# Performance work log

Hardware: AMD Instinct MI355X
Metric: run time of the kernel (lower is better)

The kernel has to match this reference:

```python
"""Hybrid decoder block: parallel RG-LRU + S5 token mixers with sigmoid-gated merge, post-LN DeepNorm residuals, squared-ReLU MLP.

Inputs: x (BATCH, SEQ, D_MODEL) float32 plus per-layer parameters stacked on a leading DEPTH axis.
Output: (BATCH, SEQ, D_MODEL).

Per layer:
  z = x @ W_in, split into [rglru_x | rglru_gate | ssm_u | gate_A | gate_B]
  y_A = (RG-LRU(conv4(rglru_x)) * gelu(rglru_gate)) @ W_A
  y_B = GLU(gelu(S5(ssm_u)))                       -> D_MODEL
  x   = LN(alpha * x + (sigmoid(gate_A) * y_A + sigmoid(gate_B) * y_B) @ W_out)
  x   = LN(alpha * x + relu(x @ W_up + b_up)^2 @ W_down + b_down)
"""
import math
import jax, jax.numpy as jnp
from jax import lax

D_MODEL = 2048
BATCH = 2
SEQ = 8192
DEPTH = 1

D_RNN = D_MODEL
RG_HEADS = 16
RG_HEAD_DIM = D_RNN // RG_HEADS
CONV_WIDTH = 4
RG_C = 8.0
D_SSM = D_MODEL // 2
SSM_GROUP = 16
SSM_GROUPS = D_SSM // SSM_GROUP
SSM_STATE = 64
D_FF = 4 * D_MODEL
D_IN = 2 * D_RNN + D_SSM + 2 * D_MODEL
LN_EPS = 1e-5


def _layernorm(x, g, b):
    xf = x.astype(jnp.float32)
    mu = jnp.mean(xf, axis=-1, keepdims=True)
    var = jnp.mean(jnp.square(xf - mu), axis=-1, keepdims=True)
    y = (xf - mu) * lax.rsqrt(var + LN_EPS)
    return (y * g.astype(jnp.float32) + b.astype(jnp.float32)).astype(x.dtype)


def _real_linear_scan(a, b):
    def combine(c1, c2):
        a1, b1 = c1
        a2, b2 = c2
        return a1 * a2, a2 * b1 + b2
    _, h = lax.associative_scan(combine, (a, b), axis=1)
    return h


def _complex_linear_scan(a_re, a_im, b_re, b_im):
    def combine(c1, c2):
        a1r, a1i, b1r, b1i = c1
        a2r, a2i, b2r, b2i = c2
        ar = a2r * a1r - a2i * a1i
        ai = a2r * a1i + a2i * a1r
        br = a2r * b1r - a2i * b1i + b2r
        bi = a2r * b1i + a2i * b1r + b2i
        return ar, ai, br, bi
    _, _, h_re, h_im = lax.associative_scan(combine, (a_re, a_im, b_re, b_im), axis=1)
    return h_re, h_im


def _causal_depthwise_conv(x, w, bias):
    c = x.shape[-1]
    y = lax.conv_general_dilated(
        x, w[:, None, :].astype(x.dtype), window_strides=(1,),
        padding=[(CONV_WIDTH - 1, 0)], dimension_numbers=("NWC", "WIO", "NWC"),
        feature_group_count=c)
    return y + bias


def _rglru_branch(xr, gate, conv_w, conv_b, wa, ba, wx, bx, lam, w_a_out):
    bsz, s, _ = xr.shape
    xc = _causal_depthwise_conv(xr, conv_w, conv_b)
    xh = xc.reshape(bsz, s, RG_HEADS, RG_HEAD_DIM)
    r = jax.nn.sigmoid(jnp.einsum("bshi,hij->bshj", xh, wa) + ba).reshape(bsz, s, D_RNN)
    i = jax.nn.sigmoid(jnp.einsum("bshi,hij->bshj", xh, wx) + bx).reshape(bsz, s, D_RNN)
    log_a = (-RG_C * r.astype(jnp.float32)) * jax.nn.softplus(-lam.astype(jnp.float32))
    a = jnp.exp(log_a)
    mult = jnp.sqrt(-jnp.expm1(2.0 * log_a))
    b = mult * (i.astype(jnp.float32) * xc.astype(jnp.float32))
    h = _real_linear_scan(a, b).astype(xr.dtype)
    return (h * jax.nn.gelu(gate)) @ w_a_out


def _s5_branch(u, a_re, a_im, log_dt, b_re, b_im, c_re, c_im, d, glu_w, glu_v):
    bsz, s, _ = u.shape
    uf = u.astype(jnp.float32).reshape(bsz, s, SSM_GROUPS, SSM_GROUP)
    dt = jnp.exp(log_dt.astype(jnp.float32))[:, None]
    lr = jnp.minimum(a_re.astype(jnp.float32), -1e-4)
    li = a_im.astype(jnp.float32)
    mag = jnp.exp(lr * dt)
    lbr = mag * jnp.cos(li * dt)
    lbi = mag * jnp.sin(li * dt)
    zr, zi = lbr - 1.0, lbi
    den = lr * lr + li * li
    fr = (zr * lr + zi * li) / den
    fi = (zi * lr - zr * li) / den
    br32, bi32 = b_re.astype(jnp.float32), b_im.astype(jnp.float32)
    bbr = fr[..., None] * br32 - fi[..., None] * bi32
    bbi = fr[..., None] * bi32 + fi[..., None] * br32
    bu_re = jnp.einsum("bsgh,gph->bsgp", uf, bbr)
    bu_im = jnp.einsum("bsgh,gph->bsgp", uf, bbi)
    shp = (1, s, SSM_GROUPS, SSM_STATE)
    h_re, h_im = _complex_linear_scan(jnp.broadcast_to(lbr, shp), jnp.broadcast_to(lbi, shp),
                                      bu_re, bu_im)
    y = (jnp.einsum("bsgp,ghp->bsgh", h_re, c_re.astype(jnp.float32))
         - jnp.einsum("bsgp,ghp->bsgh", h_im, c_im.astype(jnp.float32))
         + d.astype(jnp.float32) * uf)
    y = jax.nn.gelu(y.reshape(bsz, s, D_SSM)).astype(u.dtype)
    return (y @ glu_w) * jax.nn.sigmoid(y @ glu_v)


def setup_inputs(seed: int = 0) -> dict:
    key = jax.random.key(seed)
    ks = jax.random.split(key, 32)
    L = DEPTH
    beta = (8.0 * DEPTH) ** -0.25

    def nrm(k, shape, scale):
        return jax.random.normal(k, shape, jnp.float32) * scale

    x = nrm(ks[0], (BATCH, SEQ, D_MODEL), 1.0)
    w_in = nrm(ks[1], (L, D_MODEL, D_IN), D_MODEL ** -0.5)
    conv_w = nrm(ks[2], (L, CONV_WIDTH, D_RNN), CONV_WIDTH ** -0.5)
    conv_b = nrm(ks[3], (L, D_RNN), 0.01)
    rg_wa = nrm(ks[4], (L, RG_HEADS, RG_HEAD_DIM, RG_HEAD_DIM), RG_HEAD_DIM ** -0.5)
    rg_ba = nrm(ks[5], (L, RG_HEADS, RG_HEAD_DIM), 0.01)
    rg_wx = nrm(ks[6], (L, RG_HEADS, RG_HEAD_DIM, RG_HEAD_DIM), RG_HEAD_DIM ** -0.5)
    rg_bx = nrm(ks[7], (L, RG_HEADS, RG_HEAD_DIM), 0.01)
    a_c = jax.random.uniform(ks[8], (L, D_RNN), jnp.float32, 0.9, 0.999)
    a0 = a_c ** (1.0 / RG_C)
    rg_lambda = jnp.log(a0) - jnp.log1p(-a0)
    w_a_out = nrm(ks[9], (L, D_RNN, D_MODEL), D_RNN ** -0.5)
    n = jnp.arange(SSM_STATE, dtype=jnp.float32)
    ssm_a_re = -0.5 + nrm(ks[10], (L, SSM_GROUPS, SSM_STATE), 0.01)
    ssm_a_im = math.pi * n + nrm(ks[11], (L, SSM_GROUPS, SSM_STATE), 0.01)
    ssm_log_dt = jax.random.uniform(ks[12], (L, SSM_GROUPS), jnp.float32,
                                    math.log(1e-3), math.log(1e-1))
    ssm_b_re = nrm(ks[13], (L, SSM_GROUPS, SSM_STATE, SSM_GROUP), (2.0 * SSM_GROUP) ** -0.5)
    ssm_b_im = nrm(ks[14], (L, SSM_GROUPS, SSM_STATE, SSM_GROUP), (2.0 * SSM_GROUP) ** -0.5)
    ssm_c_re = nrm(ks[15], (L, SSM_GROUPS, SSM_GROUP, SSM_STATE), (0.5 * SSM_STATE) ** -0.5)
    ssm_c_im = nrm(ks[16], (L, SSM_GROUPS, SSM_GROUP, SSM_STATE), (0.5 * SSM_STATE) ** -0.5)
    ssm_d = nrm(ks[17], (L, SSM_GROUPS, SSM_GROUP), 1.0)
    glu_w = nrm(ks[18], (L, D_SSM, D_MODEL), D_SSM ** -0.5)
    glu_v = nrm(ks[19], (L, D_SSM, D_MODEL), D_SSM ** -0.5)
    w_out = nrm(ks[20], (L, D_MODEL, D_MODEL), beta * D_MODEL ** -0.5)
    ln1_g = 1.0 + nrm(ks[21], (L, D_MODEL), 0.02)
    ln1_b = nrm(ks[22], (L, D_MODEL), 0.02)
    mlp_w_up = nrm(ks[23], (L, D_MODEL, D_FF), beta * D_MODEL ** -0.5)
    mlp_b_up = nrm(ks[24], (L, D_FF), 0.01)
    mlp_w_down = nrm(ks[25], (L, D_FF, D_MODEL), beta * D_FF ** -0.5)
    mlp_b_down = nrm(ks[26], (L, D_MODEL), 0.01)
    ln2_g = 1.0 + nrm(ks[27], (L, D_MODEL), 0.02)
    ln2_b = nrm(ks[28], (L, D_MODEL), 0.02)
    return {"x": x, "w_in": w_in, "conv_w": conv_w, "conv_b": conv_b,
            "rg_wa": rg_wa, "rg_ba": rg_ba, "rg_wx": rg_wx, "rg_bx": rg_bx,
            "rg_lambda": rg_lambda, "w_a_out": w_a_out,
            "ssm_a_re": ssm_a_re, "ssm_a_im": ssm_a_im, "ssm_log_dt": ssm_log_dt,
            "ssm_b_re": ssm_b_re, "ssm_b_im": ssm_b_im, "ssm_c_re": ssm_c_re,
            "ssm_c_im": ssm_c_im, "ssm_d": ssm_d, "glu_w": glu_w, "glu_v": glu_v,
            "w_out": w_out, "ln1_g": ln1_g, "ln1_b": ln1_b,
            "mlp_w_up": mlp_w_up, "mlp_b_up": mlp_b_up, "mlp_w_down": mlp_w_down,
            "mlp_b_down": mlp_b_down, "ln2_g": ln2_g, "ln2_b": ln2_b}


def reference(x, w_in, conv_w, conv_b, rg_wa, rg_ba, rg_wx, rg_bx, rg_lambda, w_a_out,
              ssm_a_re, ssm_a_im, ssm_log_dt, ssm_b_re, ssm_b_im, ssm_c_re, ssm_c_im,
              ssm_d, glu_w, glu_v, w_out, ln1_g, ln1_b, mlp_w_up, mlp_b_up,
              mlp_w_down, mlp_b_down, ln2_g, ln2_b):
    alpha = (2.0 * DEPTH) ** 0.25
    splits = [D_RNN, 2 * D_RNN, 2 * D_RNN + D_SSM, 2 * D_RNN + D_SSM + D_MODEL]
    for l in range(DEPTH):
        z = x @ w_in[l]
        xr, gate_r, u_s, g_a, g_b = jnp.split(z, splits, axis=-1)
        y_a = _rglru_branch(xr, gate_r, conv_w[l], conv_b[l], rg_wa[l], rg_ba[l],
                            rg_wx[l], rg_bx[l], rg_lambda[l], w_a_out[l])
        y_b = _s5_branch(u_s, ssm_a_re[l], ssm_a_im[l], ssm_log_dt[l], ssm_b_re[l],
                         ssm_b_im[l], ssm_c_re[l], ssm_c_im[l], ssm_d[l], glu_w[l], glu_v[l])
        mix = jax.nn.sigmoid(g_a) * y_a + jax.nn.sigmoid(g_b) * y_b
        x = _layernorm(alpha * x + mix @ w_out[l], ln1_g[l], ln1_b[l])
        h = jnp.square(jax.nn.relu(x @ mlp_w_up[l] + mlp_b_up[l])) @ mlp_w_down[l] + mlp_b_down[l]
        x = _layernorm(alpha * x + h, ln2_g[l], ln2_b[l])
    return x
```

## Files before the change

### kernel.hip

```cpp
#include <hip/hip_runtime.h>
#include <hip/hip_cooperative_groups.h>
#include <cstdio>
#include <cstdint>

typedef unsigned short bf16_t;
constexpr int NB = 2, SEQ = 8192, M = NB * SEQ, D = 2048, HEADS = 16, HD = 128, DSSM = 1024, NG = 64, GS = 16, NP = 64, DFF = 8192, DIN = 9216;
constexpr int O_XR = 0, O_GR = 2048, O_U = 4096, O_GA = 5120, O_GB = 7168;
constexpr float ALPHA = 1.189207115002721f;
constexpr float LN_EPS = 1e-5f;
enum { I_X = 0, I_WIN, I_CONVW, I_CONVB, I_WA, I_BA, I_WX, I_BX, I_LAM, I_WAOUT, I_ARE, I_AIM, I_LOGDT, I_BRE, I_BIM, I_CRE, I_CIM, I_SD, I_GLUW, I_GLUV, I_WOUT,
       I_LN1G, I_LN1B, I_WUP, I_BUP, I_WDOWN, I_BDOWN, I_LN2G, I_LN2B, N_IN };

constexpr size_t MiB = 1u << 20;
constexpr size_t WS_CTL = 0;
constexpr size_t WS_S5LAM = 1 * MiB;
constexpr size_t WS_S5BBR = WS_S5LAM + 64 * 1024;
constexpr size_t WS_S5BBI = WS_S5BBR + 256 * 1024;
constexpr size_t WS_WIN = 2 * MiB;
constexpr size_t WS_WA = WS_WIN + 36 * MiB;
constexpr size_t WS_WGLU = WS_WA + 8 * MiB;
constexpr size_t WS_WOUT = WS_WGLU + 8 * MiB;
constexpr size_t WS_WUP = WS_WOUT + 8 * MiB;
constexpr size_t WS_WDOWN = WS_WUP + 32 * MiB;
constexpr size_t WS_X1B = WS_WDOWN + 32 * MiB;
// ... 409 lines not shown
#pragma unroll
                    for (int n = 0; n < 2; ++n) acc[a][b][m][n] = (f32x4){0.f, 0.f, 0.f, 0.f};
        cur = nxt; cA = nA; cB = nB; ++ui;
        if constexpr (ALIGN_EPI) { if (wr == 1) PG8_BAR; }
    }
    PG8_WAIT_V(0);
    if constexpr (!ALIGN_EPI) { if (wr == 0) PG8_BAR; }
    PG8_BAR;
#undef PG8_SA
#undef PG8_SB
#undef PG8_STAGE
#undef PG8_LDA
#undef PG8_LDB
#undef PG8_MMA
#undef PG8_WAIT_V
#undef PG8_WAIT_L
#undef PG8_BAR
#undef PG8_SCHED
}
}

namespace scan {
#define SLAS __attribute__((address_space(3)))
typedef short bf16x8 __attribute__((ext_vector_type(8)));
typedef float f32x16 __attribute__((ext_vector_type(16)));
typedef float f32x4 __attribute__((ext_vector_type(4)));
typedef unsigned u32x4 __attribute__((ext_vector_type(4)));
typedef unsigned u32x2 __attribute__((ext_vector_type(2)));
typedef __bf16 bf16x2v __attribute__((ext_vector_type(2)));
typedef float f32x2v __attribute__((ext_vector_type(2)));
#define MFMA32(a, b, c) __builtin_amdgcn_mfma_f32_32x32x16_bf16((a), (b), (c), 0, 0, 0)
__device__ __forceinline__ unsigned pk2c(float a, float b) { f32x2v f = {a, b}; bf16x2v r = __builtin_convertvector(f, bf16x2v); return __builtin_bit_cast(unsigned, r); }
__device__ __forceinline__ bf16x8 pack8(float a0, float a1, float a2, float a3, float a4, float a5, float a6, float a7) {
    u32x4 p; p.x = pk2c(a0, a1); p.y = pk2c(a2, a3); p.z = pk2c(a4, a5); p.w = pk2c(a6, a7); return __builtin_bit_cast(bf16x8, p); }
__device__ __forceinline__ int crow(int i, int hf) { return (i & 3) + 8 * (i >> 2) + 4 * hf; }
__device__ __forceinline__ float sigm(float x) { return __builtin_amdgcn_rcpf(1.f + __expf(-x)); }
__device__ __forceinline__ float gelu_t(float x) { const float u = 1.5957691216057308f * (x + 0.044715f * x * x * x); return x * sigm(u); }

constexpr int RG_NC = 32, RG_L = SEQ / RG_NC, RG_STEPS = RG_L / 16, RG_NS = NB * RG_NC;
constexpr int S5_NC = 256, S5_L = SEQ / S5_NC, S5_NS = NB * S5_NC, S5_UNITS = (S5_NS / 32) * NG;
constexpr size_t WS_RGP = WS_X1B, WS_RGS = WS_RGP + 512 * 1024, WS_RGH = WS_RGS + 512 * 1024;
constexpr size_t WS_S5S = WS_X1B + 2 * MiB, WS_S5H = WS_S5S + 16 * MiB;
static_assert(WS_S5H + 16 * MiB <= WS_Z, "scan scratch fits the X1B region");

constexpr float LOG2E = 1.4426950408889634f;
__device__ __forceinline__ void rglru_pack_weights(const float* __restrict__ wa, const float* __restrict__ wx, bf16_t* RGW, int idx) {
    const int lane = idx & 63, ks = (idx >> 6) & 7, gate = (idx >> 9) & 1, w4 = (idx >> 10) & 3, hd = idx >> 12;
    const float* p = (gate ? wx : wa) + (size_t)hd * HD * HD + (size_t)(16 * ks + 8 * (lane >> 5)) * HD + w4 * 32 + (lane & 31);
    ((bf16x8*)RGW)[idx] = pack8(-LOG2E * p[0], -LOG2E * p[HD], -LOG2E * p[2 * HD], -LOG2E * p[3 * HD], -LOG2E * p[4 * HD], -LOG2E * p[5 * HD], -LOG2E * p[6 * HD], -LOG2E * p[7 * HD]);
}
constexpr int RG_T_BYTES = 8704, RG_HB_LDS = 4 * RG_T_BYTES;
constexpr unsigned ROWB = DIN * 2;
#define RG_BARRIER() do { asm volatile("s_waitcnt lgkmcnt(0)" ::: "memory"); __builtin_amdgcn_s_barrier(); asm volatile("" ::: "memory"); } while (0)
template <bool PASS_B>
__device__ __forceinline__ void rglru_pass(SLAS unsigned char* lds, bf16_t* Z, const float* __restrict__ conv_w, const float* __restrict__ conv_b, const bf16_t* __restrict__ RGW, const float* __restrict__ ba,
                                           const float* __restrict__ bxp, const float* __restrict__ lam, float* RGP, float* RGS, const float* RGH, int bx, int G, int wave_s) {
    const int tid = fresh_tid(wave_s);
    const int lane = tid & 63, wave = wave_s, hb = wave >> 2, w4 = wave & 3;
    const int col = lane & 31, hf = lane >> 5;
    SLAS unsigned char* base = lds + hb * RG_HB_LDS;
#define RG_A(i) (base + (i) * RG_T_BYTES)
#define RG_G() (base + 2 * RG_T_BYTES)
#define RG_H() (base + 3 * RG_T_BYTES)
    const __amdgpu_buffer_rsrc_t zr = __builtin_amdgcn_make_buffer_rsrc(Z, 0, 0x7fffffff, 0x00020000);
    for (int ub = bx; ub < 256; ub += G) {
        const int unit = 2 * ub + hb, hd = unit & 15, sp = unit >> 4;
        const int cs = w4 >> 1, th = w4 & 1, cp = lane, s_conv = 2 * sp + cs, chc = hd * HD + 2 * cp;
        const int cconv = s_conv % RG_NC;
        const unsigned tok0 = (unsigned)((s_conv / RG_NC) * SEQ + cconv * RG_L);
        const unsigned vgc = (tok0 * DIN + O_GR + chc) * 2u;
        const unsigned vx3 = (tok0 * DIN + O_XR + chc) * 2u - (cconv > 0 ? 3u * ROWB : 0u);
        const int radj = cconv > 0 ? 0 : -3;
        const float2 cw0 = *(const float2*)(conv_w + 0 * D + chc), cw1 = *(const float2*)(conv_w + 1 * D + chc), cw2 = *(const float2*)(conv_w + 2 * D + chc), cw3 = *(const float2*)(conv_w + 3 * D + chc), cbv = *(const float2*)(conv_b + chc);
        const unsigned iooff = (unsigned)(4 * cs * 272 + 4 * cp);
        const int s_scan = 2 * sp + hf, ch = hd * HD + w4 * 32 + col;
        const float nba = -LOG2E * ba[ch], nbx = -LOG2E * bxp[ch], lac2 = -8.f * LOG2E * log1pf(expf(-lam[ch]));
        const unsigned scoff = (unsigned)(4 * hf * 272 + (w4 * 32 + col) * 2);
        bf16x8 Br[8], Bi[8];
        {
            const bf16x8* wf = (const bf16x8*)RGW + (size_t)((hd * 4 + w4) * 2) * 8 * 64 + lane;
#pragma unroll
            for (int ks = 0; ks < 8; ++ks) { Br[ks] = wf[ks * 64]; Bi[ks] = wf[(8 + ks) * 64]; }
        }
        float h = PASS_B ? RGH[(size_t)s_scan * D + ch] : 0.f, P = 1.f;
        unsigned X[11], GV[8];
        f32x16 accR, accI;
#define RG_TROW(k) (((k) & 3) + 8 * ((k) >> 2))
#define RG_LOADX(st) do { _Pragma("unroll") for (int j = 0; j < 11; ++j) { const int ridx = 16 * (st) + 8 * th + j + radj; \
            X[j] = (ridx >= 0) ? __builtin_amdgcn_raw_buffer_load_b32(zr, vx3, (unsigned)ridx * ROWB, 0) : 0u; } } while (0)
#define RG_LOADG(st) do { _Pragma("unroll") for (int j = 0; j < 8; ++j) GV[j] = __builtin_amdgcn_raw_buffer_load_b32(zr, vgc, (unsigned)(16 * (st) + 8 * th + j) * ROWB, 0); } while (0)
#define RG_CONV(st) do { SLAS unsigned char* At = RG_A((st) & 1) + iooff; float xl[11], xh[11]; \
            _Pragma("unroll") for (int j = 0; j < 11; ++j) { xl[j] = __uint_as_float(X[j] << 16); xh[j] = __uint_as_float(X[j] & 0xffff0000u); } \
            _Pragma("unroll") for (int j = 0; j < 8; ++j) { \
                const float c0 = fmaf(cw0.x, xl[j], fmaf(cw1.x, xl[j + 1], fmaf(cw2.x, xl[j + 2], fmaf(cw3.x, xl[j + 3], cbv.x)))); \
                const float c1 = fmaf(cw0.y, xh[j], fmaf(cw1.y, xh[j + 1], fmaf(cw2.y, xh[j + 2], fmaf(cw3.y, xh[j + 3], cbv.y)))); \
                *(SLAS unsigned*)(At + RG_TROW(8 * th + j) * 272) = pk2c(c0, c1); } } while (0)
#define RG_PUTG() do { SLAS unsigned char* Gt = RG_G() + iooff; _Pragma("unroll") for (int j = 0; j < 8; ++j) *(SLAS unsigned*)(Gt + RG_TROW(8 * th + j) * 272) = GV[j]; } while (0)
#define RG_COPYOUT(st) do { const SLAS unsigned char* Ht = RG_H() + iooff; _Pragma("unroll") for (int j = 0; j < 8; ++j) \
            __builtin_amdgcn_raw_buffer_store_b32(*(const SLAS unsigned*)(Ht + RG_TROW(8 * th + j) * 272), zr, vgc, (unsigned)(16 * (st) + 8 * th + j) * ROWB, 0); } while (0)
#define RG_MFMA(st) do { const SLAS unsigned char* At = RG_A((st) & 1); \
            _Pragma("unroll") for (int i = 0; i < 16; ++i) { accR[i] = nba; accI[i] = nbx; } \
            _Pragma("unroll") for (int ks = 0; ks < 8; ++ks) { const bf16x8 af = *(const SLAS bf16x8*)(At + col * 272 + (16 * ks + 8 * hf) * 2); accR = MFMA32(af, Br[ks], accR); accI = MFMA32(af, Bi[ks], accI); } } while (0)
#define RG_GATES(st) do { const SLAS unsigned char* Ax = RG_A((st) & 1) + scoff; const SLAS unsigned char* Gx = RG_G() + scoff; SLAS unsigned char* Hx = RG_H() + scoff; \
            _Pragma("unroll") for (int i = 0; i < 16; ++i) { \
                const float xc = bf2f(*(const SLAS bf16_t*)(Ax + RG_TROW(i) * 272)); \
                const float r = __builtin_amdgcn_rcpf(1.f + __builtin_amdgcn_exp2f(accR[i])), ig = __builtin_amdgcn_rcpf(1.f + __builtin_amdgcn_exp2f(accI[i])); \
                const float av = __builtin_amdgcn_exp2f(r * lac2); \
                const float mult = __builtin_amdgcn_sqrtf(fmaf(-av, av, 1.f)); \
                h = fmaf(av, h, (mult * ig) * xc); \
                if (PASS_B) { const float gv = bf2f(*(const SLAS bf16_t*)(Gx + RG_TROW(i) * 272)); *(SLAS bf16_t*)(Hx + RG_TROW(i) * 272) = (bf16_t)(pk2c(h * gv, 0.f) & 0xffffu); } \
                else P *= av; } } while (0)
        RG_LOADX(0); if (PASS_B) RG_LOADG(0);
        RG_CONV(0);
        RG_LOADX(1);
        RG_BARRIER();
        for (int p = 0; p < 2 * RG_STEPS + 2; ++p) {
            const int q = p - 1 - hb;
            if (q >= -1 && q <= 2 * RG_STEPS - 1) {
                if (q & 1) {
                    const int t = (q - 1) >> 1;
                    if (PASS_B && t >= 0) RG_COPYOUT(t);
                    if (t + 1 < RG_STEPS) RG_MFMA(t + 1);
                    if (t + 2 < RG_STEPS) RG_CONV(t + 2);
                    if (PASS_B && t + 1 < RG_STEPS) RG_PUTG();
                    if (t + 3 < RG_STEPS) RG_LOADX(t + 3);
                    if (PASS_B && t + 2 < RG_STEPS) RG_LOADG(t + 2);
                } else {
                    RG_GATES(q >> 1);
                }
            }
            RG_BARRIER();
        }
        if (!PASS_B) { RGP[(size_t)s_scan * D + ch] = P; RGS[(size_t)s_scan * D + ch] = h; }
#undef RG_TROW
#undef RG_LOADX
#undef RG_LOADG
#undef RG_CONV
#undef RG_PUTG
#undef RG_COPYOUT
#undef RG_MFMA
#undef RG_GATES
    }
#undef RG_A
#undef RG_G
#undef RG_H
}
__device__ __forceinline__ void rglru_carry(const float* RGP, const float* RGS, float* RGH, int idx) {
    const int b = idx / D, ch = idx % D; float H = 0.f;
#pragma unroll 8
    for (int c = 0; c < RG_NC; ++c) { const size_t o = (size_t)(b * RG_NC + c) * D + ch; RGH[o] = H; H = RGP[o] * H + RGS[o]; }
}

// ... 52 lines not shown
                for (int i = 0; i < 16; ++i) y[i] = 0.f;
                y = MFMA32(Adh, u, y); y = MFMA32(Adl, u, y);
#pragma unroll
                for (int T = 0; T < 4; ++T)
#pragma unroll
                    for (int sk = 0; sk < 2; ++sk) { const bf16x8 xb = pack8(h[T][8 * sk], h[T][8 * sk + 1], h[T][8 * sk + 2], h[T][8 * sk + 3], h[T][8 * sk + 4], h[T][8 * sk + 5], h[T][8 * sk + 6], h[T][8 * sk + 7]);
                        y = MFMA32(Ac[T][sk], xb, y); }
                u32x2 o0, o1; o0.x = pk2c(gelu_t(y[0]), gelu_t(y[1])); o0.y = pk2c(gelu_t(y[2]), gelu_t(y[3])); o1.x = pk2c(gelu_t(y[4]), gelu_t(y[5])); o1.y = pk2c(gelu_t(y[6]), gelu_t(y[7]));
                bf16_t* zo = zu + (size_t)step * DIN + 4 * hf;
                *(u32x2*)zo = o0; *(u32x2*)(zo + 8) = o1;
            }
            u = un;
        }
        if (!PASS_B) {
#pragma unroll
            for (int T = 0; T < 4; ++T)
#pragma unroll
                for (int i = 0; i < 16; ++i) S5S[s5_idx(g, T, crow(i, hf), s)] = h[T][i];
        }
    }
}
__device__ __forceinline__ void s5_carry(const float2* __restrict__ lamtab, const float* S5S, float* S5H, int idx) {
    const int b = idx / (NG * NP), gp = idx % (NG * NP), g = gp / NP, p = gp % NP;
    float2 L = lamtab[gp];
#pragma unroll
    for (int k = 0; k < 5; ++k) { const float nr = L.x * L.x - L.y * L.y, ni = 2.f * L.x * L.y; L.x = nr; L.y = ni; }
    static_assert(S5_L == 32, "lambda^L by 5 squarings");
    const size_t ore = ((size_t)(g * 128 + p)) * S5_NS + (size_t)b * S5_NC, oim = ore + (size_t)64 * S5_NS;
    const f32x4* sre = (const f32x4*)(S5S + ore); const f32x4* sim = (const f32x4*)(S5S + oim);
    f32x4* hre = (f32x4*)(S5H + ore); f32x4* him = (f32x4*)(S5H + oim);
    float Hr = 0.f, Hi = 0.f;
#pragma unroll 4
    for (int c4 = 0; c4 < S5_NC / 4; ++c4) {
        const f32x4 vr = sre[c4], vi = sim[c4]; f32x4 orr, oi;
#pragma unroll
        for (int j = 0; j < 4; ++j) { orr[j] = Hr; oi[j] = Hi; const float nr = L.x * Hr - L.y * Hi + vr[j], ni = L.x * Hi + L.y * Hr + vi[j]; Hr = nr; Hi = ni; }
        hre[c4] = orr; him[c4] = oi;
    }
}
}

namespace cg = cooperative_groups;
#define LAS __attribute__((address_space(3)))
constexpr int NWAVES = 8, NTHREADS = NWAVES * 64;
constexpr int LDS_BYTES = 147456;
typedef float f32x4 __attribute__((ext_vector_type(4)));
typedef unsigned u32x4 __attribute__((ext_vector_type(4)));
typedef unsigned u32x2 __attribute__((ext_vector_type(2)));
struct Args { const float* in[N_IN]; float* out; unsigned char* ws; int ph_lo, ph_hi; };
static_assert(sizeof(Args) == (N_IN + 2) * 8 + 8, "Args has no padding");

__device__ __forceinline__ unsigned pk2(float lo, float hi) { return pg8::cvt_pk_bf16(lo, hi); }
__device__ __forceinline__ int rowmap(int mode, int n) { return mode == 0 ? n : ((n >> 7) * 256 + (mode == 2 ? 128 : 0) + (n & 127)); }
__device__ __forceinline__ void p0_transpose_item(const float* __restrict__ W, int K, int N, bf16_t* __restrict__ WT, int mode, LAS float* scr, int item, int lane) {
    const int nblk = N / 32, kb = item / nblk, nb = item % nblk, k0 = 64 * kb, n0 = 32 * nb;
#pragma unroll 8
    for (int i = 0; i < 32; ++i) { const int kk = 2 * i + (lane >> 5); scr[kk * 33 + (lane & 31)] = W[(size_t)(k0 + kk) * N + n0 + (lane & 31)]; }
    asm volatile("s_waitcnt lgkmcnt(0)" ::: "memory");
    const int c = lane & 7, rbase = rowmap(mode, n0);
#pragma unroll
    for (int j = 0; j < 4; ++j) { const int n = (lane >> 3) + 8 * j; const LAS float* s = scr + (8 * c) * 33 + n;
        u32x4 o; o.x = pk2(s[0 * 33], s[1 * 33]); o.y = pk2(s[2 * 33], s[3 * 33]); o.z = pk2(s[4 * 33], s[5 * 33]); o.w = pk2(s[6 * 33], s[7 * 33]);
        *(u32x4*)(WT + (size_t)(rbase + n) * K + k0 + 8 * c) = o; }
    asm volatile("s_waitcnt lgkmcnt(0)" ::: "memory");
}
__device__ __forceinline__ float wave_sum(float v) {
#pragma unroll
    for (int o = 1; o < 64; o <<= 1) v += __shfl_xor(v, o);
    return v;
}
__device__ __forceinline__ void ln_row(float* xrow, const float* __restrict__ g, const float* __restrict__ bt, bf16_t* orow, int lane) {
    f32x4* xr = (f32x4*)xrow + lane;
    f32x4 v[8]; float s = 0.f;
#pragma unroll
    for (int j = 0; j < 8; ++j) { v[j] = xr[64 * j]; s += (v[j].x + v[j].y) + (v[j].z + v[j].w); }
    const float mean = wave_sum(s) * (1.f / D); float s2 = 0.f;
#pragma unroll
    for (int j = 0; j < 8; ++j) { v[j] = v[j] - mean; s2 += (v[j].x * v[j].x + v[j].y * v[j].y) + (v[j].z * v[j].z + v[j].w * v[j].w); }
    const float rstd = rsqrtf(wave_sum(s2) * (1.f / D) + LN_EPS);
#pragma unroll
    for (int j = 0; j < 8; ++j) { const f32x4 gv = *((const f32x4*)g + lane + 64 * j), bv = *((const f32x4*)bt + lane + 64 * j);
        const f32x4 y = v[j] * rstd * gv + bv; xr[64 * j] = y;
        if (orow) { u32x2 w; w.x = pk2(y.x, y.y); w.y = pk2(y.z, y.w); *((u32x2*)orow + lane + 64 * j) = w; } }
}


#define XB_TMO      128
#define XB_XCNT(j)  (256  + 64 * (j))
#define XB_XSUB(j)  (1280 + 64 * (j))
#define XB_XGEN(j)  (2304 + 64 * (j))
#define XB_TOP      3328
#define XB_TOPGEN   3392
#define XCD_BAR_WORDS 3456
#define XB_SPIN_CAP (1u << 18)
__device__ __forceinline__ unsigned xb_ld(unsigned* p)              { return __hip_atomic_load(p, __ATOMIC_RELAXED, __HIP_MEMORY_SCOPE_AGENT); }
__device__ __forceinline__ unsigned xb_add(unsigned* p, unsigned v) { return __hip_atomic_fetch_add(p, v, __ATOMIC_RELAXED, __HIP_MEMORY_SCOPE_AGENT); }
__device__ __forceinline__ unsigned xb_xcc_id() { return (unsigned)__builtin_amdgcn_s_getreg((3 << 11) | 20) & 0xFu; }
#define XB_SPIN(cond, bar) do { unsigned _sp = 0; while (cond) { __builtin_amdgcn_s_sleep(1); \
    if ((++_sp & 255u) == 0u) { if (xb_ld(&(bar)[XB_TMO])) break; if (_sp > XB_SPIN_CAP) { atomicAdd(&(bar)[XB_TMO], 1u); break; } } } } while (0)
struct XcdBarrier { unsigned* bar; unsigned x; volatile LAS unsigned* st; };
__device__ __forceinline__ XcdBarrier xcd_barrier_post(unsigned* bar, volatile LAS unsigned* st, int wave_s) {
    XcdBarrier b; b.bar = bar; b.x = xb_xcc_id(); b.st = st;
    if (fresh_tid(wave_s) == 0) (void)xb_add(&bar[XB_XCNT(b.x)], 1u);
    return b;
}
__device__ __forceinline__ void xcd_barrier_complete(unsigned* bar, unsigned x, unsigned& nloc, unsigned& nx) {
    const unsigned G = gridDim.x * gridDim.y * gridDim.z;
    unsigned sum, cnt, mine, sp = 0u;
    for (;;) {
        sum = 0u; cnt = 0u; mine = 0u;
#pragma unroll
        for (unsigned j = 0; j < 16; ++j) { const unsigned c = xb_ld(&bar[XB_XCNT(j)]); sum += c; cnt += (c > 0u) ? 1u : 0u; mine = (j == x) ? c : mine; }
        if (sum == G) break;
        __builtin_amdgcn_s_sleep(1);
        if ((++sp & 255u) == 0u) { if (xb_ld(&bar[XB_TMO])) break; if (sp > XB_SPIN_CAP) { atomicAdd(&bar[XB_TMO], 1u); break; } }
    }
    nloc = mine > 0u ? mine : 1u; nx = cnt > 0u ? cnt : 1u;
}
// ... 2 lines not shown
    __syncthreads();
    if (fresh_tid(wave_s) == 0) {
        unsigned* bar = b.bar;
        __builtin_amdgcn_s_waitcnt(0);
        unsigned nloc = b.st[0], nx = b.st[1];
        if (nloc == 0u) { xcd_barrier_complete(bar, b.x, nloc, nx); b.st[0] = nloc; b.st[1] = nx; }
        const unsigned old = xb_add(&bar[XB_XSUB(b.x)], 1u);
        const unsigned gen = old / nloc;
        if (old + 1u == (gen + 1u) * nloc) {
            __builtin_amdgcn_fence(__ATOMIC_RELEASE, "agent");
            asm volatile("s_waitcnt vmcnt(0)" ::: "memory");
            const unsigned og = xb_add(&bar[XB_TOP], 1u);
            const unsigned tg = og / nx;
            if (og + 1u == (tg + 1u) * nx) xb_add(&bar[XB_TOPGEN], 1u);
            else XB_SPIN(xb_ld(&bar[XB_TOPGEN]) == tg, bar);
            __builtin_amdgcn_fence(__ATOMIC_ACQUIRE, "agent");
            xb_add(&bar[XB_XGEN(b.x)], 1u);
            asm volatile("s_waitcnt vmcnt(0)" ::: "memory");
        } else {
            XB_SPIN(xb_ld(&bar[XB_XGEN(b.x)]) == gen, bar);
            __builtin_amdgcn_fence(__ATOMIC_ACQUIRE, "agent");
            asm volatile("s_waitcnt vmcnt(0)" ::: "memory");
        }
    }
    __syncthreads();
}

__global__ void __launch_bounds__(NTHREADS, 2) mk_fwd(Args a) {
    extern __shared__ __attribute__((aligned(16))) unsigned char lds_raw[];
    LAS unsigned char* lds = (LAS unsigned char*)lds_raw;
    cg::grid_group grid = cg::this_grid();
    const int wave_s = __builtin_amdgcn_readfirstlane(threadIdx.x >> 6);
#define FRESH_IDS() const int tid = fresh_tid(wave_s), lane = tid & 63, wave = wave_s, gw = bx * NWAVES + wave; (void)lane; (void)gw
    const int G = gridDim.x, bx = blockIdx.x;
    const int NGW = G * NWAVES;
    unsigned char* ws = a.ws;
    bf16_t *Wt_in = (bf16_t*)(ws + WS_WIN), *Wt_a = (bf16_t*)(ws + WS_WA), *Wt_glu = (bf16_t*)(ws + WS_WGLU), *Wt_out = (bf16_t*)(ws + WS_WOUT), *Wt_up = (bf16_t*)(ws + WS_WUP), *Wt_down = (bf16_t*)(ws + WS_WDOWN);
    bf16_t *X1B = (bf16_t*)(ws + WS_X1B), *Z = (bf16_t*)(ws + WS_Z), *HMID = (bf16_t*)(ws + WS_Z), *XB = (bf16_t*)a.out;
    const int lo = a.ph_lo, hi = a.ph_hi;
#ifndef MK_DUP
#define MK_DUP 0
#endif
#define DUP(k) (((MK_DUP >> (k)) & 1) != 0)
#define IN(k) (lo <= (k) && (k) < hi)
    volatile LAS unsigned* MISC = (volatile LAS unsigned*)(lds + LDS_BYTES - 64);
    { const int t0 = fresh_tid(wave_s); if (t0 < 16) MISC[t0] = 0u; }
    __syncthreads();
    XcdBarrier xbar = xcd_barrier_post((unsigned*)(ws + WS_CTL), MISC, wave_s);
#ifndef MK_CG_SEAMS
#define MK_CG_SEAMS 0
#endif
#define SEAM(k) do { if (IN(k) && IN((k) + 1)) { if ((k) < MK_CG_SEAMS) grid.sync(); else xcd_barrier(xbar, wave_s); } } while (0)

    if (IN(0)) {
        FRESH_IDS();
        LAS float* scr = (LAS float*)(lds + wave * 16384);
        constexpr int I_IN = (D / 64) * (DIN / 32), I_A = (D / 64) * (D / 32), I_GL = (DSSM / 64) * (D / 32), I_UP = (D / 64) * (DFF / 32), I_DN = (DFF / 64) * (D / 32);
        constexpr int NITEMS = I_IN + 2 * I_A + 2 * I_GL + I_UP + I_DN;
        for (int it = gw; it < NITEMS; it += NGW) {
            int r = it;
            if (r < I_IN) { p0_transpose_item(a.in[I_WIN], D, DIN, Wt_in, 0, scr, r, lane); continue; } r -= I_IN;
            if (r < I_A) { p0_transpose_item(a.in[I_WAOUT], D, D, Wt_a, 0, scr, r, lane); continue; } r -= I_A;
            if (r < I_GL) { p0_transpose_item(a.in[I_GLUW], DSSM, D, Wt_glu, 1, scr, r, lane); continue; } r -= I_GL;
            if (r < I_GL) { p0_transpose_item(a.in[I_GLUV], DSSM, D, Wt_glu, 2, scr, r, lane); continue; } r -= I_GL;
            if (r < I_A) { p0_transpose_item(a.in[I_WOUT], D, D, Wt_out, 0, scr, r, lane); continue; } r -= I_A;
            if (r < I_UP) { p0_transpose_item(a.in[I_WUP], D, DFF, Wt_up, 0, scr, r, lane); continue; } r -= I_UP;
            p0_transpose_item(a.in[I_WDOWN], DFF, D, Wt_down, 0, scr, r, lane);
        }
        {
            const float* x = a.in[I_X]; const size_t n8 = (size_t)M * D / 8;
            for (size_t i = (size_t)bx * NTHREADS + tid; i < n8; i += (size_t)G * NTHREADS) {
                const f32x4 v0 = *((const f32x4*)x + 2 * i), v1 = *((const f32x4*)x + 2 * i + 1);
                u32x4 w; w.x = pk2(v0.x, v0.y); w.y = pk2(v0.z, v0.w); w.z = pk2(v1.x, v1.y); w.w = pk2(v1.z, v1.w);
                *((u32x4*)XB + i) = w; }
        }
        for (int idx = bx * NTHREADS + tid; idx < 16 * 4 * 2 * 8 * 64; idx += G * NTHREADS) scan::rglru_pack_weights(a.in[I_WA], a.in[I_WX], (bf16_t*)(ws + WS_RGW), idx);
        {
            const int idx = bx * NTHREADS + tid;
            if (idx < NG * NP) {
                float2* lam = (float2*)(ws + WS_S5LAM); float* bbr = (float*)(ws + WS_S5BBR); float* bbi = (float*)(ws + WS_S5BBI);
                const int g = idx / NP;
                const double dt = exp((double)a.in[I_LOGDT][g]);
                const double lr = fmin((double)a.in[I_ARE][idx], -1e-4), li = (double)a.in[I_AIM][idx];
                const double mag = exp(lr * dt), lbr = mag * cos(li * dt), lbi = mag * sin(li * dt);
                const double zr = lbr - 1.0, zi = lbi, den = lr * lr + li * li;
                const double fr = (zr * lr + zi * li) / den, fi = (zi * lr - zr * li) / den;
                lam[idx] = make_float2((float)lbr, (float)lbi);
                for (int h = 0; h < GS; ++h) { const double br = a.in[I_BRE][idx * GS + h], bi = a.in[I_BIM][idx * GS + h];
                    bbr[idx * GS + h] = (float)(fr * br - fi * bi); bbi[idx * GS + h] = (float)(fr * bi + fi * br); }
            }
        }
        __syncthreads();
    }
    SEAM(0);
    if (IN(1)) { pg8::Gemm g{XB, D, Wt_in, D, M, DIN, D}; pg8::StaticOrder S; S.init(M, DIN, G, bx); pg8::gemm_phase(lds, g, S, pg8::EpiZ{Z}, wave_s); if (DUP(1)) pg8::gemm_phase(lds, g, S, pg8::EpiZ{Z}, wave_s); }
    SEAM(1);
    {
        const float2* lamtab = (const float2*)(ws + WS_S5LAM); const float* bbr = (const float*)(ws + WS_S5BBR); const float* bbi = (const float*)(ws + WS_S5BBI);
        const bf16_t* RGW = (const bf16_t*)(ws + WS_RGW); float *RGP = (float*)(ws + scan::WS_RGP), *RGS = (float*)(ws + scan::WS_RGS), *RGH = (float*)(ws + scan::WS_RGH), *S5S = (float*)(ws + scan::WS_S5S), *S5H = (float*)(ws + scan::WS_S5H);
        if (IN(2)) {
            FRESH_IDS();
            scan::rglru_pass<false>(lds, Z, a.in[I_CONVW], a.in[I_CONVB], RGW, a.in[I_BA], a.in[I_BX], a.in[I_LAM], RGP, RGS, RGH, bx, G, wave_s);
            scan::s5_pass<false>(Z, lamtab, bbr, bbi, a.in[I_CRE], a.in[I_CIM], a.in[I_SD], S5S, S5H, (LAS scan::f32x2v*)(lds + 2 * scan::RG_HB_LDS + wave * 512), gw, NGW, lane);
            if (DUP(2)) { __syncthreads(); scan::rglru_pass<false>(lds, Z, a.in[I_CONVW], a.in[I_CONVB], RGW, a.in[I_BA], a.in[I_BX], a.in[I_LAM], RGP, RGS, RGH, bx, G, wave_s); }
            if (DUP(12)) { scan::s5_pass<false>(Z, lamtab, bbr, bbi, a.in[I_CRE], a.in[I_CIM], a.in[I_SD], S5S, S5H, (LAS scan::f32x2v*)(lds + 2 * scan::RG_HB_LDS + wave * 512), gw, NGW, lane); }
        }
        SEAM(2);
        if (IN(3)) {
            FRESH_IDS();
            if (tid < 48) for (int idx = bx * 48 + tid; idx < NB * NG * NP + NB * D; idx += G * 48) {
                if (idx < NB * NG * NP) scan::s5_carry(lamtab, S5S, S5H, idx); else scan::rglru_carry(RGP, RGS, RGH, idx - NB * NG * NP); }
            if (DUP(3)) { if (tid < 48) for (int idx = bx * 48 + tid; idx < NB * NG * NP + NB * D; idx += G * 48) {
                if (idx < NB * NG * NP) scan::s5_carry(lamtab, S5S, S5H, idx); else scan::rglru_carry(RGP, RGS, RGH, idx - NB * NG * NP); } }
        }
        SEAM(3);
        if (IN(4)) {
            FRESH_IDS();
            scan::rglru_pass<true>(lds, Z, a.in[I_CONVW], a.in[I_CONVB], RGW, a.in[I_BA], a.in[I_BX], a.in[I_LAM], RGP, RGS, RGH, bx, G, wave_s);
            scan::s5_pass<true>(Z, lamtab, bbr, bbi, a.in[I_CRE], a.in[I_CIM], a.in[I_SD], S5S, S5H, (LAS scan::f32x2v*)(lds + 2 * scan::RG_HB_LDS + wave * 512), gw, NGW, lane);
        }
        SEAM(4);
    }
    if (IN(5)) { pg8::Gemm g{Z + O_U, DIN, Wt_glu, DSSM, M, 2 * D, DSSM}; pg8::StaticOrder S; S.init(M, 2 * D, G, bx); pg8::gemm_phase(lds, g, S, pg8::EpiGlu{Z}, wave_s); }
    SEAM(5);
    if (IN(6)) { pg8::Gemm g{Z + O_GR, DIN, Wt_a, D, M, D, D}; pg8::StaticOrder S; S.init(M, D, G, bx); pg8::gemm_phase(lds, g, S, pg8::EpiMix{Z}, wave_s); }
    SEAM(6);
    if (IN(7)) { pg8::Gemm g{Z + O_GA, DIN, Wt_out, D, M, D, D}; pg8::StaticOrder S; S.init(M, D, G, bx); pg8::gemm_phase(lds, g, S, pg8::EpiR1{a.in[I_X], a.out}, wave_s); if (DUP(7)) pg8::gemm_phase(lds, g, S, pg8::EpiR1{a.in[I_X], a.out}, wave_s); }
    SEAM(7);
    if (IN(8)) { FRESH_IDS(); for (int m = gw; m < M; m += NGW) ln_row(a.out + (size_t)m * D, a.in[I_LN1G], a.in[I_LN1B], X1B + (size_t)m * D, lane); }
    SEAM(8);
    if (IN(9)) { pg8::Gemm g{X1B, D, Wt_up, D, M, DFF, D}; pg8::StaticOrder S; S.init(M, DFF, G, bx); pg8::gemm_phase(lds, g, S, pg8::EpiUp{HMID, a.in[I_BUP]}, wave_s); if (DUP(9)) pg8::gemm_phase(lds, g, S, pg8::EpiUp{HMID, a.in[I_BUP]}, wave_s); }
    SEAM(9);
    if (IN(10)) { pg8::Gemm g{HMID, DFF, Wt_down, DFF, M, D, DFF}; pg8::StaticOrder S; S.init(M, D, G, bx); pg8::gemm_phase(lds, g, S, pg8::EpiR2{a.out, a.in[I_BDOWN]}, wave_s); }
    SEAM(10);
    if (IN(11)) { FRESH_IDS(); for (int m = gw; m < M; m += NGW) ln_row(a.out + (size_t)m * D, a.in[I_LN2G], a.in[I_LN2B], nullptr, lane); }
#undef IN
#undef SEAM
}

#ifndef MK_SCAN_NAIVE
#define MK_SCAN_NAIVE 0
#endif
static hipError_t launch_mk(Args& a, int lo, int hi, int grid, hipStream_t stream) {
    a.ph_lo = lo; a.ph_hi = hi; void* args[] = {&a};
    return hipLaunchCooperativeKernel((const void*)mk_fwd, dim3(grid), dim3(NTHREADS), args, LDS_BYTES, stream);
}
extern "C" void kernel_launch(void* const* d_in, const int* in_sizes, int n_in, void* d_out, int out_size, void* d_ws, size_t ws_size, hipStream_t stream) {
    static int grid = 0;
    if (grid == 0) {
        if (n_in != N_IN || out_size != M * D || ws_size < WS_END) { fprintf(stderr, "kernel_launch: unexpected shapes (n_in %d out %d ws %zu)\n", n_in, out_size, ws_size); grid = -1; return; }
        int dev = 0, cus = 0, per_cu = 0;
        if (hipGetDevice(&dev) != hipSuccess || hipDeviceGetAttribute(&cus, hipDeviceAttributeMultiprocessorCount, dev) != hipSuccess) { grid = -1; return; }
        if (hipFuncSetAttribute((const void*)mk_fwd, hipFuncAttributeMaxDynamicSharedMemorySize, LDS_BYTES) != hipSuccess) { fprintf(stderr, "kernel_launch: hipFuncSetAttribute failed\n"); grid = -1; return; }
        if (hipOccupancyMaxActiveBlocksPerMultiprocessor(&per_cu, (const void*)mk_fwd, NTHREADS, LDS_BYTES) != hipSuccess || per_cu < 1) { fprintf(stderr, "kernel_launch: occupancy query says %d\n", per_cu); grid = -1; return; }
        grid = cus;
#if MK_SCAN_NAIVE
        (void)hipFuncSetAttribute((const void*)nv::k_rglru, hipFuncAttributeMaxDynamicSharedMemorySize, (2 * HD * HD + HD) * 4);
#endif
    }
    if (grid < 0) return;
    Args a{};
    for (int i = 0; i < N_IN; ++i) a.in[i] = (const float*)d_in[i];
    a.out = (float*)d_out; a.ws = (unsigned char*)d_ws;
    hipError_t e;
    if (hipMemsetAsync((char*)d_ws + WS_CTL, 0, 16384, stream) != hipSuccess) { fprintf(stderr, "kernel_launch: memset of the barrier words failed\n"); return; }
#if MK_SCAN_NAIVE
    unsigned char* ws = (unsigned char*)d_ws; bf16_t* Z = (bf16_t*)(ws + WS_Z);
    e = launch_mk(a, 0, 2, grid, stream);
    nv::k_rglru<<<NB * HEADS, 128, (2 * HD * HD + HD) * 4, stream>>>(Z, a.in[I_CONVW], a.in[I_CONVB], a.in[I_WA], a.in[I_BA], a.in[I_WX], a.in[I_BX], a.in[I_LAM]);
    nv::k_s5<<<NB * NG, 64, 0, stream>>>(Z, (const float2*)(ws + WS_S5LAM), (const float*)(ws + WS_S5BBR), (const float*)(ws + WS_S5BBI), a.in[I_CRE], a.in[I_CIM], a.in[I_SD]);
    if (e == hipSuccess) e = launch_mk(a, 5, 12, grid, stream);
#else
// ... 5 lines not shown
```

Measured before the change: 2.239 ms.

## Defer late weight transposes into idle scan-phase waves and double-buffer transpose loads

Phase 0 now transposes only W_in. The transposes for the other weights (W_A, GLU, W_out, up, down) are split into three ranges and run by waves that sit idle during the RG-LRU/S5 scan and carry phases, so the startup phase gets shorter. The transpose loop is also software-pipelined: the next item's 32 global loads are issued into registers before the current item is written through LDS. It also adds DUP-gated dry-run and repeat paths, which look like timing probes. The risks are extra register pressure, LDS use at a new offset that must not collide with scan scratch, and load imbalance in the scan phases.

```diff
diff --git a/kernel.hip b/kernel.hip
--- a/kernel.hip
+++ b/kernel.hip
@@ -485,9 +485,9 @@
 constexpr int RG_T_BYTES = 8704, RG_HB_LDS = 4 * RG_T_BYTES;
 constexpr unsigned ROWB = DIN * 2;
 #define RG_BARRIER() do { asm volatile("s_waitcnt lgkmcnt(0)" ::: "memory"); __builtin_amdgcn_s_barrier(); asm volatile("" ::: "memory"); } while (0)
-template <bool PASS_B>
+template <bool PASS_B, bool DRY = false>
 __device__ __forceinline__ void rglru_pass(SLAS unsigned char* lds, bf16_t* Z, const float* __restrict__ conv_w, const float* __restrict__ conv_b, const bf16_t* __restrict__ RGW, const float* __restrict__ ba,
-                                           const float* __restrict__ bxp, const float* __restrict__ lam, float* RGP, float* RGS, const float* RGH, int bx, int G, int wave_s) {
+                                           const float* __restrict__ bxp, const float* __restrict__ lam, float* RGP, float* RGS, const float* RGH, int bx, int G, int wave_s, bf16_t* dry = nullptr) {
     const int tid = fresh_tid(wave_s);
     const int lane = tid & 63, wave = wave_s, hb = wave >> 2, w4 = wave & 3;
     const int col = lane & 31, hf = lane >> 5;
@@ -496,6 +496,7 @@
 #define RG_G() (base + 2 * RG_T_BYTES)
 #define RG_H() (base + 3 * RG_T_BYTES)
     const __amdgpu_buffer_rsrc_t zr = __builtin_amdgcn_make_buffer_rsrc(Z, 0, 0x7fffffff, 0x00020000);
+    const __amdgpu_buffer_rsrc_t zw = DRY ? __builtin_amdgcn_make_buffer_rsrc(dry, 0, 0x7fffffff, 0x00020000) : zr;
     for (int ub = bx; ub < 256; ub += G) {
         const int unit = 2 * ub + hb, hd = unit & 15, sp = unit >> 4;
         const int cs = w4 >> 1, th = w4 & 1, cp = lane, s_conv = 2 * sp + cs, chc = hd * HD + 2 * cp;
@@ -530,7 +531,7 @@
                 *(SLAS unsigned*)(At + RG_TROW(8 * th + j) * 272) = pk2c(c0, c1); } } while (0)
 #define RG_PUTG() do { SLAS unsigned char* Gt = RG_G() + iooff; _Pragma("unroll") for (int j = 0; j < 8; ++j) *(SLAS unsigned*)(Gt + RG_TROW(8 * th + j) * 272) = GV[j]; } while (0)
 #define RG_COPYOUT(st) do { const SLAS unsigned char* Ht = RG_H() + iooff; _Pragma("unroll") for (int j = 0; j < 8; ++j) \
-            __builtin_amdgcn_raw_buffer_store_b32(*(const SLAS unsigned*)(Ht + RG_TROW(8 * th + j) * 272), zr, vgc, (unsigned)(16 * (st) + 8 * th + j) * ROWB, 0); } while (0)
+            __builtin_amdgcn_raw_buffer_store_b32(*(const SLAS unsigned*)(Ht + RG_TROW(8 * th + j) * 272), zw, DRY ? (vgc & 0x3ffffffu) : vgc, (unsigned)(16 * (st) + 8 * th + j) * ROWB, 0); } while (0)
 #define RG_MFMA(st) do { const SLAS unsigned char* At = RG_A((st) & 1); \
             _Pragma("unroll") for (int i = 0; i < 16; ++i) { accR[i] = nba; accI[i] = nbx; } \
             _Pragma("unroll") for (int ks = 0; ks < 8; ++ks) { const bf16x8 af = *(const SLAS bf16x8*)(At + col * 272 + (16 * ks + 8 * hf) * 2); accR = MFMA32(af, Br[ks], accR); accI = MFMA32(af, Bi[ks], accI); } } while (0)
@@ -689,18 +690,32 @@
 
 __device__ __forceinline__ unsigned pk2(float lo, float hi) { return pg8::cvt_pk_bf16(lo, hi); }
 __device__ __forceinline__ int rowmap(int mode, int n) { return mode == 0 ? n : ((n >> 7) * 256 + (mode == 2 ? 128 : 0) + (n & 127)); }
-__device__ __forceinline__ void p0_transpose_item(const float* __restrict__ W, int K, int N, bf16_t* __restrict__ WT, int mode, LAS float* scr, int item, int lane) {
-    const int nblk = N / 32, kb = item / nblk, nb = item % nblk, k0 = 64 * kb, n0 = 32 * nb;
-#pragma unroll 8
-    for (int i = 0; i < 32; ++i) { const int kk = 2 * i + (lane >> 5); scr[kk * 33 + (lane & 31)] = W[(size_t)(k0 + kk) * N + n0 + (lane & 31)]; }
+struct TItem { const float* W; bf16_t* WT; int K, N, mode, item; };
+__device__ __forceinline__ void titem_load(const TItem& t, float (&v)[32], int lane) {
+    const int nblk = t.N / 32, kb = t.item / nblk, nb = t.item % nblk;
+    const float* p = t.W + (size_t)(64 * kb + (lane >> 5)) * t.N + 32 * nb + (lane & 31);
+#pragma unroll
+    for (int i = 0; i < 32; ++i) v[i] = p[(size_t)(2 * i) * t.N];
+}
+__device__ __forceinline__ void titem_finish(const TItem& t, const float (&v)[32], LAS float* scr, int lane) {
+    const int nblk = t.N / 32, kb = t.item / nblk, nb = t.item % nblk, k0 = 64 * kb, n0 = 32 * nb;
+#pragma unroll
+    for (int i = 0; i < 32; ++i) scr[(2 * i + (lane >> 5)) * 33 + (lane & 31)] = v[i];
     asm volatile("s_waitcnt lgkmcnt(0)" ::: "memory");
-    const int c = lane & 7, rbase = rowmap(mode, n0);
+    const int c = lane & 7, rbase = rowmap(t.mode, n0);
 #pragma unroll
     for (int j = 0; j < 4; ++j) { const int n = (lane >> 3) + 8 * j; const LAS float* s = scr + (8 * c) * 33 + n;
         u32x4 o; o.x = pk2(s[0 * 33], s[1 * 33]); o.y = pk2(s[2 * 33], s[3 * 33]); o.z = pk2(s[4 * 33], s[5 * 33]); o.w = pk2(s[6 * 33], s[7 * 33]);
-        *(u32x4*)(WT + (size_t)(rbase + n) * K + k0 + 8 * c) = o; }
+        *(u32x4*)(t.WT + (size_t)(rbase + n) * t.K + k0 + 8 * c) = o; }
     asm volatile("s_waitcnt lgkmcnt(0)" ::: "memory");
 }
+#define TRANSPOSE_RUN(MK, lo_, hi_, widx_, nw_, scr_, lane_) do { int it_ = (lo_) + (widx_); \
+        if (it_ < (hi_)) { float va_[32], vb_[32]; TItem ca_ = MK(it_), cb_ = ca_; titem_load(ca_, va_, lane_); \
+            for (;;) { \
+                const bool hb_ = it_ + (nw_) < (hi_); if (hb_) { cb_ = MK(it_ + (nw_)); titem_load(cb_, vb_, lane_); } \
+                titem_finish(ca_, va_, scr_, lane_); if (!hb_) break; it_ += (nw_); \
+                const bool ha_ = it_ + (nw_) < (hi_); if (ha_) { ca_ = MK(it_ + (nw_)); titem_load(ca_, va_, lane_); } \
+                titem_finish(cb_, vb_, scr_, lane_); if (!ha_) break; it_ += (nw_); } } } while (0)
 __device__ __forceinline__ float wave_sum(float v) {
 #pragma unroll
     for (int o = 1; o < 64; o <<= 1) v += __shfl_xor(v, o);
@@ -809,21 +824,22 @@
 #endif
 #define SEAM(k) do { if (IN(k) && IN((k) + 1)) { if ((k) < MK_CG_SEAMS) grid.sync(); else xcd_barrier(xbar, wave_s); } } while (0)
 
-    if (IN(0)) {
+    constexpr int L_A = (D / 64) * (D / 32), L_GL = (DSSM / 64) * (D / 32), L_UP = (D / 64) * (DFF / 32), L_DN = (DFF / 64) * (D / 32), L_TOTAL = 2 * L_A + 2 * L_GL + L_UP + L_DN;
+    constexpr int L_CUT1 = 8192, L_CUT2 = 16384;
+    auto mk_late = [&](int it) -> TItem { int r = it;
+        if (r < L_A) return TItem{a.in[I_WAOUT], Wt_a, D, D, 0, r}; r -= L_A;
+        if (r < L_GL) return TItem{a.in[I_GLUW], Wt_glu, DSSM, D, 1, r}; r -= L_GL;
+        if (r < L_GL) return TItem{a.in[I_GLUV], Wt_glu, DSSM, D, 2, r}; r -= L_GL;
+        if (r < L_A) return TItem{a.in[I_WOUT], Wt_out, D, D, 0, r}; r -= L_A;
+        if (r < L_UP) return TItem{a.in[I_WUP], Wt_up, D, DFF, 0, r}; r -= L_UP;
+        return TItem{a.in[I_WDOWN], Wt_down, DFF, D, 0, r}; };
+    auto mk_in = [&](int it) -> TItem { return TItem{a.in[I_WIN], Wt_in, D, DIN, 0, it}; };
+#define LATE_ITEMS(lo_, hi_, widx_, nw_) TRANSPOSE_RUN(mk_late, lo_, hi_, widx_, nw_, (LAS float*)(lds + 73728 + wave * 8448), lane)
+    for (int rep0 = 0; rep0 < (DUP(0) ? 2 : 1); ++rep0) if (IN(0)) {
         FRESH_IDS();
         LAS float* scr = (LAS float*)(lds + wave * 16384);
-        constexpr int I_IN = (D / 64) * (DIN / 32), I_A = (D / 64) * (D / 32), I_GL = (DSSM / 64) * (D / 32), I_UP = (D / 64) * (DFF / 32), I_DN = (DFF / 64) * (D / 32);
-        constexpr int NITEMS = I_IN + 2 * I_A + 2 * I_GL + I_UP + I_DN;
-        for (int it = gw; it < NITEMS; it += NGW) {
-            int r = it;
-            if (r < I_IN) { p0_transpose_item(a.in[I_WIN], D, DIN, Wt_in, 0, scr, r, lane); continue; } r -= I_IN;
-            if (r < I_A) { p0_transpose_item(a.in[I_WAOUT], D, D, Wt_a, 0, scr, r, lane); continue; } r -= I_A;
-            if (r < I_GL) { p0_transpose_item(a.in[I_GLUW], DSSM, D, Wt_glu, 1, scr, r, lane); continue; } r -= I_GL;
-            if (r < I_GL) { p0_transpose_item(a.in[I_GLUV], DSSM, D, Wt_glu, 2, scr, r, lane); continue; } r -= I_GL;
-            if (r < I_A) { p0_transpose_item(a.in[I_WOUT], D, D, Wt_out, 0, scr, r, lane); continue; } r -= I_A;
-            if (r < I_UP) { p0_transpose_item(a.in[I_WUP], D, DFF, Wt_up, 0, scr, r, lane); continue; } r -= I_UP;
-            p0_transpose_item(a.in[I_WDOWN], DFF, D, Wt_down, 0, scr, r, lane);
-        }
+        constexpr int I_IN = (D / 64) * (DIN / 32);
+        TRANSPOSE_RUN(mk_in, 0, I_IN, gw, NGW, scr, lane);
         {
             const float* x = a.in[I_X]; const size_t n8 = (size_t)M * D / 8;
             for (size_t i = (size_t)bx * NTHREADS + tid; i < n8; i += (size_t)G * NTHREADS) {
@@ -859,6 +875,7 @@
             FRESH_IDS();
             scan::rglru_pass<false>(lds, Z, a.in[I_CONVW], a.in[I_CONVB], RGW, a.in[I_BA], a.in[I_BX], a.in[I_LAM], RGP, RGS, RGH, bx, G, wave_s);
             scan::s5_pass<false>(Z, lamtab, bbr, bbi, a.in[I_CRE], a.in[I_CIM], a.in[I_SD], S5S, S5H, (LAS scan::f32x2v*)(lds + 2 * scan::RG_HB_LDS + wave * 512), gw, NGW, lane);
+            if (gw >= scan::S5_UNITS) LATE_ITEMS(0, L_CUT1, gw - scan::S5_UNITS, NGW - scan::S5_UNITS);
             if (DUP(2)) { __syncthreads(); scan::rglru_pass<false>(lds, Z, a.in[I_CONVW], a.in[I_CONVB], RGW, a.in[I_BA], a.in[I_BX], a.in[I_LAM], RGP, RGS, RGH, bx, G, wave_s); }
             if (DUP(12)) { scan::s5_pass<false>(Z, lamtab, bbr, bbi, a.in[I_CRE], a.in[I_CIM], a.in[I_SD], S5S, S5H, (LAS scan::f32x2v*)(lds + 2 * scan::RG_HB_LDS + wave * 512), gw, NGW, lane); }
         }
@@ -867,14 +884,17 @@
             FRESH_IDS();
             if (tid < 48) for (int idx = bx * 48 + tid; idx < NB * NG * NP + NB * D; idx += G * 48) {
                 if (idx < NB * NG * NP) scan::s5_carry(lamtab, S5S, S5H, idx); else scan::rglru_carry(RGP, RGS, RGH, idx - NB * NG * NP); }
+            if (wave >= 1) LATE_ITEMS(L_CUT1, L_CUT2, bx * (NWAVES - 1) + wave - 1, G * (NWAVES - 1));
             if (DUP(3)) { if (tid < 48) for (int idx = bx * 48 + tid; idx < NB * NG * NP + NB * D; idx += G * 48) {
                 if (idx < NB * NG * NP) scan::s5_carry(lamtab, S5S, S5H, idx); else scan::rglru_carry(RGP, RGS, RGH, idx - NB * NG * NP); } }
         }
         SEAM(3);
         if (IN(4)) {
             FRESH_IDS();
+            if (DUP(4)) scan::rglru_pass<true, true>(lds, Z, a.in[I_CONVW], a.in[I_CONVB], RGW, a.in[I_BA], a.in[I_BX], a.in[I_LAM], RGP, RGS, RGH, bx, G, wave_s, (bf16_t*)a.out);
             scan::rglru_pass<true>(lds, Z, a.in[I_CONVW], a.in[I_CONVB], RGW, a.in[I_BA], a.in[I_BX], a.in[I_LAM], RGP, RGS, RGH, bx, G, wave_s);
             scan::s5_pass<true>(Z, lamtab, bbr, bbi, a.in[I_CRE], a.in[I_CIM], a.in[I_SD], S5S, S5H, (LAS scan::f32x2v*)(lds + 2 * scan::RG_HB_LDS + wave * 512), gw, NGW, lane);
+            if (gw >= scan::S5_UNITS) LATE_ITEMS(L_CUT2, L_TOTAL, gw - scan::S5_UNITS, NGW - scan::S5_UNITS);
         }
         SEAM(4);
     }
```

Result: no change. 2.213 ms (-1.2%).
